# Performance work log

Measured on AMD Instinct MI355X. Metric: run time of the kernel, lower is better.

The kernel has to match this reference:

```python
"""Hybrid diffusion / flow-matching backbone layer over latent tokens with a context prefix.

One trunk layer (DEPTH of them, stacked weights) = two adaLN-modulated residual sub-layers:
  1) parallel token-mixer branches with sigmoid-gated merge (Griffin-style):
     - branch A: multi-head latent attention (DeepSeek-V3 style low-rank q / kv, decoupled
       rotary key with 2-D axial rotary over the latent grid, QK-norm); latent queries attend
       in one softmax to all latent keys + all context keys, context queries attend to context keys.
     - branch B: FNet Fourier mixing: Re(FFT2 over (positions, group channels)) per channel group,
       context and latent as separate sequences, then a linear map.
     One combined input projection feeds both branches and their gates; one output projection.
  2) expert-choice routed SwiGLU mixture of experts (16 experts, capacity factor 2), each
     sample's latent tokens (and each sample's context tokens) routed as their own set.
Inputs:  x (BATCH, SEQ, D_MODEL), c (BATCH, D_MODEL), ctx (BATCH, CTX_LEN, D_MODEL), c_ctx (D_MODEL,)
Output:  latent stream (BATCH, SEQ, D_MODEL)
"""
import jax, jax.numpy as jnp
from jax import lax

D_MODEL = 1024
BATCH = 32
SEQ = 2048
DEPTH = 1

GRID_W = 64
CTX_LEN = 256
MLA_HEADS = 8
QK_NOPE = 64
QK_ROPE = 32
QK_DIM = QK_NOPE + QK_ROPE
V_DIM = 64
Q_LORA = 384
KV_LORA = 256
ROPE_THETA = 10000.0
Q_BLOCK = 128
F_GROUPS = 4
F_GROUP_DIM = 128
D_F = F_GROUPS * F_GROUP_DIM
OFF_Q = 0
OFF_KV = OFF_Q + Q_LORA
OFF_KPE = OFF_KV + KV_LORA
OFF_F = OFF_KPE + QK_ROPE
OFF_GA = OFF_F + D_F
OFF_GB = OFF_GA + D_MODEL
N_IN = OFF_GB + D_MODEL
N_EXPERTS = 16
D_EXPERT = 512
CAPACITY_FACTOR = 2
EPS = 1e-6


def _rms(x, g):
    xf = x.astype(jnp.float32)
    y = xf * lax.rsqrt(jnp.mean(xf * xf, axis=-1, keepdims=True) + EPS)
    return (y * g.astype(jnp.float32)).astype(x.dtype)


def _modulate(h, shift, scale):
    return h * (1.0 + scale) + shift


def _axial_tables(pos_row, pos_col, dtype):
    half = QK_ROPE // 2
    n_freq = half // 2
    inv_freq = 1.0 / (ROPE_THETA ** (jnp.arange(n_freq, dtype=jnp.float32) / n_freq))

    def tab(pos):
        ang = pos.astype(jnp.float32)[:, None] * inv_freq[None, :]
        ang = jnp.concatenate([ang, ang], axis=-1)[None, :, None, :]
        return jnp.cos(ang).astype(dtype), jnp.sin(ang).astype(dtype)

    cr, sr = tab(pos_row)
    cc, scol = tab(pos_col)
    return cr, sr, cc, scol


def _rope_axis(x, cos, sin):
    x1, x2 = jnp.split(x, 2, axis=-1)
    return x * cos + jnp.concatenate([-x2, x1], axis=-1) * sin


def _rope_2d(x, tabs):
    cr, sr, cc, scol = tabs
    xr, xc = jnp.split(x, 2, axis=-1)
    return jnp.concatenate([_rope_axis(xr, cr, sr), _rope_axis(xc, cc, scol)], axis=-1)


def _mla_qkv(p, q_a_g, kv_a_g, w_q_up, w_kv_up, q_g, k_g, tabs):
    """p: combined projection (B, T, N_IN). Returns q, k (B,T,H,QK_DIM), v (B,T,H,V_DIM)."""
    B, T, _ = p.shape
    cq = _rms(p[..., OFF_Q:OFF_KV], q_a_g)
    ckv = _rms(p[..., OFF_KV:OFF_KPE], kv_a_g)
    k_pe = p[..., OFF_KPE:OFF_F]
    q = (cq @ w_q_up).reshape(B, T, MLA_HEADS, QK_DIM)
    kv = (ckv @ w_kv_up).reshape(B, T, MLA_HEADS, QK_NOPE + V_DIM)
    k_nope, v = kv[..., :QK_NOPE], kv[..., QK_NOPE:]
    k = jnp.concatenate([k_nope, jnp.broadcast_to(k_pe[:, :, None, :], (B, T, MLA_HEADS, QK_ROPE))], axis=-1)
    q = _rms(q, q_g)
    k = _rms(k, k_g)
    if tabs is not None:
        q = jnp.concatenate([q[..., :QK_NOPE], _rope_2d(q[..., QK_NOPE:], tabs)], axis=-1)
        k = jnp.concatenate([k[..., :QK_NOPE], _rope_2d(k[..., QK_NOPE:], tabs)], axis=-1)
    return q, k, v


def _attend_dense(q, k, v):
    s = jnp.einsum('bqhd,bkhd->bhqk', q, k, preferred_element_type=jnp.float32) * (QK_DIM ** -0.5)
    pr = jax.nn.softmax(s, axis=-1).astype(v.dtype)
    return jnp.einsum('bhqk,bkhd->bqhd', pr, v)


def _attend_latent(q, k_lat, v_lat, k_ctx, v_ctx):
    """Latent queries: one softmax over all latent keys + all context keys, swept in query blocks."""
    B, T, H, _ = q.shape
    k_all = jnp.concatenate([k_lat, k_ctx], axis=1)
    v_all = jnp.concatenate([v_lat, v_ctx], axis=1)
    nb = T // Q_BLOCK
    qb = jnp.moveaxis(q.reshape(B, nb, Q_BLOCK, H, QK_DIM), 1, 0)
    o = lax.map(lambda qi: _attend_dense(qi, k_all, v_all), qb)
    return jnp.moveaxis(o, 0, 1).reshape(B, T, H * V_DIM)


def _fourier(f):
    """Re(FFT2) over (positions, channels) of each channel group; f (B, T, D_F)."""
    B, T, _ = f.shape
    fg = f.reshape(B, T, F_GROUPS, F_GROUP_DIM).astype(jnp.float32)
    y = jnp.fft.fft2(fg, axes=(1, 3), norm="ortho").real
    return y.reshape(B, T, D_F).astype(f.dtype)


def _expert_choice(h, w_r, w_g, w_u, w_d):
    """Each expert picks its top-C tokens of each sample's set; h (B, T, D)."""
    B, T, D = h.shape
    cap = (CAPACITY_FACTOR * T) // N_EXPERTS
    logits = jnp.einsum('btd,de->bte', h, w_r, preferred_element_type=jnp.float32)
    aff = jax.nn.softmax(logits, axis=-1)
    gate, idx = lax.top_k(jnp.swapaxes(aff, 1, 2), cap)
    xe = jax.vmap(lambda hb, ib: hb[ib])(h, idx)
    a = jnp.einsum('becd,edf->becf', xe, w_g)
    u = jnp.einsum('becd,edf->becf', xe, w_u)
    ye = jnp.einsum('becf,efd->becd', jax.nn.silu(a) * u, w_d) * gate[..., None].astype(h.dtype)
    return jax.vmap(lambda yb, ib: jnp.zeros((T, D), yb.dtype).at[ib.reshape(-1)].add(yb.reshape(-1, D)))(ye, idx)


def _merge(p, attn_o, four_o, w_o_attn, w_fourier, w_out):
    ga = jax.nn.sigmoid(p[..., OFF_GA:OFF_GB])
    gb = jax.nn.sigmoid(p[..., OFF_GB:N_IN])
    return (ga * (attn_o @ w_o_attn) + gb * (four_o @ w_fourier)) @ w_out


def setup_inputs(seed: int = 0) -> dict:
    key = jax.random.key(seed)
    ks = jax.random.split(key, 24)
    L, D = DEPTH, D_MODEL

    def nrm(k, shape, fan_in, mult=1.0):
        return jax.random.normal(k, shape, jnp.float32) * (mult * fan_in ** -0.5)

    def gain(k, shape):
        return 1.0 + 0.02 * jax.random.normal(k, shape, jnp.float32)

    return {
        "x": jax.random.normal(ks[0], (BATCH, SEQ, D), jnp.float32),
        "c": jax.random.normal(ks[1], (BATCH, D), jnp.float32),
        "ctx": jax.random.normal(ks[2], (BATCH, CTX_LEN, D), jnp.float32),
        "c_ctx": 0.5 * jax.random.normal(ks[3], (D,), jnp.float32),
        "w_mod": nrm(ks[4], (L, D, 6 * D), D, 0.5),
        "b_mod": 0.02 * jax.random.normal(ks[5], (L, 6 * D), jnp.float32),
        "norm1_g": gain(ks[6], (L, D)),
        "w_in": nrm(ks[7], (L, D, N_IN), D),
        "q_a_norm_g": gain(ks[8], (L, Q_LORA)),
        "kv_a_norm_g": gain(ks[9], (L, KV_LORA)),
        "w_q_up": nrm(ks[10], (L, Q_LORA, MLA_HEADS * QK_DIM), Q_LORA),
        "w_kv_up": nrm(ks[11], (L, KV_LORA, MLA_HEADS * (QK_NOPE + V_DIM)), KV_LORA),
        "q_norm_g": gain(ks[12], (L, QK_DIM)),
        "k_norm_g": gain(ks[13], (L, QK_DIM)),
        "w_o_attn": nrm(ks[14], (L, MLA_HEADS * V_DIM, D), MLA_HEADS * V_DIM),
        "w_fourier": nrm(ks[15], (L, D_F, D), D_F),
        "w_out": nrm(ks[16], (L, D, D), D),
        "norm2_g": gain(ks[17], (L, D)),
        "w_router": nrm(ks[18], (L, D, N_EXPERTS), D),
        "w_e_gate": nrm(ks[19], (L, N_EXPERTS, D, D_EXPERT), D),
        "w_e_up": nrm(ks[20], (L, N_EXPERTS, D, D_EXPERT), D),
        "w_e_down": nrm(ks[21], (L, N_EXPERTS, D_EXPERT, D), D_EXPERT),
    }


def reference(x, c, ctx, c_ctx, w_mod, b_mod, norm1_g, w_in, q_a_norm_g, kv_a_norm_g,
              w_q_up, w_kv_up, q_norm_g, k_norm_g, w_o_attn, w_fourier, w_out, norm2_g,
              w_router, w_e_gate, w_e_up, w_e_down):
    T = x.shape[1]
    rows = T // GRID_W
    pos_row = jnp.repeat(jnp.arange(rows, dtype=jnp.int32), GRID_W)
    pos_col = jnp.tile(jnp.arange(GRID_W, dtype=jnp.int32), rows)
    tabs = _axial_tables(pos_row, pos_col, x.dtype)
    s_lat = jax.nn.silu(c)
    s_ctx = jax.nn.silu(c_ctx)

    for l in range(DEPTH):
        last = l == DEPTH - 1
        mod_l = (s_lat @ w_mod[l] + b_mod[l])[:, None, :]
        mod_c = s_ctx @ w_mod[l] + b_mod[l]
        sh1, sc1, g1, sh2, sc2, g2 = jnp.split(mod_l, 6, axis=-1)
        csh1, csc1, cg1, csh2, csc2, cg2 = jnp.split(mod_c, 6, axis=-1)

        h = _modulate(_rms(x, norm1_g[l]), sh1, sc1)
        hc = _modulate(_rms(ctx, norm1_g[l]), csh1, csc1)
        p = h @ w_in[l]
        pc = hc @ w_in[l]
        mla_w = (q_a_norm_g[l], kv_a_norm_g[l], w_q_up[l], w_kv_up[l], q_norm_g[l], k_norm_g[l])
        q, k, v = _mla_qkv(p, *mla_w, tabs)
        qc, kc, vc = _mla_qkv(pc, *mla_w, None)
        attn_lat = _attend_latent(q, k, v, kc, vc)
        four_lat = _fourier(p[..., OFF_F:OFF_GA])
        x = x + g1 * _merge(p, attn_lat, four_lat, w_o_attn[l], w_fourier[l], w_out[l])

        if not last:
            B = ctx.shape[0]
            attn_ctx = _attend_dense(qc, kc, vc).reshape(B, CTX_LEN, MLA_HEADS * V_DIM)
            four_ctx = _fourier(pc[..., OFF_F:OFF_GA])
            ctx = ctx + cg1 * _merge(pc, attn_ctx, four_ctx, w_o_attn[l], w_fourier[l], w_out[l])

        moe_w = (w_router[l], w_e_gate[l], w_e_up[l], w_e_down[l])
        h2 = _modulate(_rms(x, norm2_g[l]), sh2, sc2)
        x = x + g2 * _expert_choice(h2, *moe_w)
        if not last:
            hc2 = _modulate(_rms(ctx, norm2_g[l]), csh2, csc2)
            ctx = ctx + cg2 * _expert_choice(hc2, *moe_w)
    return x
```

## Files before the change

kernel.hip:

```cpp
#include <hip/hip_runtime.h>
#include <hip/hip_cooperative_groups.h>
#include <cstdio>
#include <cstring>
#include <cstdint>
namespace cg = cooperative_groups;

#define DI __device__ __forceinline__
typedef unsigned short bf16_t;
typedef short bf16x8 __attribute__((ext_vector_type(8)));
typedef float f32x16 __attribute__((ext_vector_type(16)));
#define MFMA(a, b, c) __builtin_amdgcn_mfma_f32_32x32x16_bf16((a), (b), (c), 0, 0, 0)

constexpr int NB = 32, SEQ = 2048, DM = 1024, NT = NB * SEQ, CTXL = 256, NC = NB * CTXL;
constexpr int NH = 8, QKD = 96, VD = 64, QL = 384, KVL = 256, NKEY = SEQ + CTXL;
constexpr int N_IN = 3232, NINP = 3328;
constexpr int NE = 16, DE = 512, CAP = 256;
constexpr float EPS = 1e-6f;
constexpr int LDQKV = 672, LDCKV = 288;
constexpr int NTH = 512, NWV = 8;
constexpr int SMEM_BYTES = 147456;

struct TJob {
  const float* src; bf16_t* dst; const float* scale;
  int K, ldS, n_off, n_cnt, dst_row0, mode, batch, tiles_n, tile_start, pad0;
// ... 403 lines not shown
    if (hasNext) decode(Ln, tokTileN, ftN);
    f32x16 acc[4][2];
#pragma unroll
    for (int a = 0; a < 4; ++a)
#pragma unroll
      for (int b = 0; b < 2; ++b) acc[a][b] = zero16();
    const bf16_t* Ab = p.WinT + (size_t)ft * 256 * DM;
    const bf16_t* Bb = p.h + (size_t)tokTile * 256 * DM;
    const bf16_t* AbN = p.WinT + (size_t)ftN * 256 * DM;
    const bf16_t* BbN = p.h + (size_t)tokTileN * 256 * DM;
    float dummy = 0.f;
    gemm8x<4, 2, 2, 4, false, 2>(acc, [&](int row) { return Ab + (size_t)row * DM; }, [&](int row) { return Bb + (size_t)row * DM; }, DM, smem, dummy,
                              pre, hasNext, [&](int row) { return AbN + (size_t)row * DM; }, [&](int row) { return BbN + (size_t)row * DM; });
    pre = hasNext;
    char* tile = smem + EPI_OFF;
    bf16_t* base; int ld, c0 = 0, c1 = 32;
    if (lat) {
      const size_t tok0 = (size_t)tokTile * 256;
      if (ft < 3) { base = p.pqkv + tok0 * LDQKV + ft * 256; ld = LDQKV; if (ft == 2) c1 = 20; }
      else if (ft < 5) { base = p.pf + tok0 * 512 + (ft - 3) * 256; ld = 512; }
      else { base = p.pg + tok0 * 2048 + (ft - 5) * 256; ld = 2048; }
    } else {
      const size_t ct0 = (size_t)(tokTile - 256) * 256;
      base = p.pckv + ct0 * LDCKV + ft * 256 - 384; ld = LDCKV;
      if (ft == 1) c0 = 16; else c1 = 20;
    }
    if (ft >= 5) stage_half<4, 2, 4, 0>(acc, tile, 528, [](float v) { return sigmoidf_(v); });
    else stage_half<4, 2, 4, 0>(acc, tile, 528, [](float v) { return v; });
    lds_sync();
    copy_tile(tile, 528, 128, 5, [&](int rl) { return base + (size_t)((rl >> 5) * 64 + (rl & 31)) * ld; }, c0, c1);
    lds_sync();
    if (ft >= 5) stage_half<4, 2, 4, 1>(acc, tile, 528, [](float v) { return sigmoidf_(v); });
    else stage_half<4, 2, 4, 1>(acc, tile, 528, [](float v) { return v; });
    lds_sync();
    copy_tile(tile, 528, 128, 5, [&](int rl) { return base + (size_t)((rl >> 5) * 64 + 32 + (rl & 31)) * ld; }, c0, c1);
  }
}

DI void rope_pair(float& x1, float& x2, const float* tab) { const float c = tab[0], s = tab[1]; const float a = x1 * c - x2 * s, b = x2 * c + x1 * s; x1 = a; x2 = b; }

DI void phase3(const Params& p, char* smem) {
  const int t = tid_(), lane = t & 63, w = t >> 6, r = lane & 31, hh = lane >> 5;
  const int nKV = 288, nQ = 256, nCh = 128;
  const int xcd = blockIdx.x & 7, jl = blockIdx.x >> 3, nl = gridDim.x >> 3;
  for (int it = jl; it < nKV + nQ + nCh; it += nl) {
    if (it < nKV) {
      const int tl_ = it >> 3, hd = it & 7;
      const bool lat = tl_ < 32;
      const bf16_t* Bb; int ldb; const bf16_t* kpeb;
      int b, key0;
      if (lat) { const int tokTile = xcd * 32 + tl_; Bb = p.pqkv + (size_t)tokTile * 256 * LDQKV + QL; ldb = LDQKV; kpeb = p.pqkv + (size_t)tokTile * 256 * LDQKV + 640; b = tokTile >> 3; key0 = (tokTile & 7) * 256; }
      else { const int ct = xcd * 4 + (tl_ - 32); Bb = p.pckv + (size_t)ct * 256 * LDCKV; ldb = LDCKV; kpeb = Bb + 256; b = ct; key0 = SEQ; }
      const bf16_t* Ab = p.WkvT + (size_t)hd * 128 * KVL;
      f32x16 acc[4][1];
#pragma unroll
      for (int a = 0; a < 4; ++a) acc[a][0] = zero16();
      float sumsq = 0.f;
      gemm8<4, 1, 1, 8, true>(acc, [&](int row) { return Ab + (size_t)row * KVL; }, [&](int row) { return Bb + (size_t)row * ldb; }, KVL, smem, sumsq);
      sumsq += __shfl_xor(sumsq, 32);
      const float ra = rsqrtf(sumsq * (1.f / KVL) + EPS);
      const int tl = w * 32 + r;
      const int key = key0 + tl;
      float kp[16];
#pragma unroll
      for (int q = 0; q < 4; ++q) {
        const uint2 u = *(const uint2*)(kpeb + (size_t)tl * ldb + 8 * q + 4 * hh);
        kp[4 * q + 0] = bf_lo(u.x); kp[4 * q + 1] = bf_hi(u.x); kp[4 * q + 2] = bf_lo(u.y); kp[4 * q + 3] = bf_hi(u.y);
      }
      float ss = 0.f;
#pragma unroll
      for (int tm = 0; tm < 4; ++tm)
#pragma unroll
        for (int i = 0; i < 16; ++i) { const float v = acc[tm][0][i] * ra; acc[tm][0][i] = v; if (tm < 2) ss += v * v; }
#pragma unroll
      for (int i = 0; i < 16; ++i) ss += kp[i] * kp[i];
      ss += __shfl_xor(ss, 32);
      const float rk = rsqrtf(ss * (1.f / QKD) + EPS);
#pragma unroll
      for (int i = 0; i < 16; ++i) kp[i] *= rk * p.k_norm_g[64 + crow(i, hh)];
      if (lat) {
        const int pos = key;
        const float* tr = p.ropeTab + ((pos >> 6) * 8 + 4 * hh) * 2;
        const float* tc = p.ropeTab + ((pos & 63) * 8 + 4 * hh) * 2;
#pragma unroll
        for (int i = 0; i < 4; ++i) { rope_pair(kp[i], kp[i + 4], tr + 2 * i); rope_pair(kp[8 + i], kp[12 + i], tc + 2 * i); }
      }
      {
        char* kt_ = smem; char* vt_ = smem + 256 * 208;
        char* kd = kt_ + tl * 208;
#pragma unroll
        for (int tm = 0; tm < 2; ++tm)
#pragma unroll
          for (int q = 0; q < 4; ++q) {
            const int f = tm * 32 + 8 * q + 4 * hh;
            const float4 g = *(const float4*)(p.k_norm_g + f);
            uint2 o; o.x = pk_bf16(acc[tm][0][4 * q] * rk * g.x, acc[tm][0][4 * q + 1] * rk * g.y); o.y = pk_bf16(acc[tm][0][4 * q + 2] * rk * g.z, acc[tm][0][4 * q + 3] * rk * g.w);
            *(uint2*)(kd + f * 2) = o;
          }
#pragma unroll
        for (int q = 0; q < 4; ++q) {
          uint2 o; o.x = pk_bf16(kp[4 * q], kp[4 * q + 1]); o.y = pk_bf16(kp[4 * q + 2], kp[4 * q + 3]);
          *(uint2*)(kd + (64 + 8 * q + 4 * hh) * 2) = o;
        }
#pragma unroll
        for (int tm = 2; tm < 4; ++tm)
#pragma unroll
          for (int i = 0; i < 16; ++i) *(bf16_t*)(vt_ + ((tm - 2) * 32 + crow(i, hh)) * 528 + tl * 2) = f2bf(acc[tm][0][i]);
        lds_sync();
        const int tc_ = tid_();
        bf16_t* Kg = p.K + ((size_t)(b * NH + hd) * NKEY + key0) * QKD;
#pragma unroll
        for (int i = 0; i < 6; ++i) {
          const int id = tc_ + NTH * i, row = id / 12, ch = id % 12;
          *(uint4*)(Kg + row * QKD + ch * 8) = *(const uint4*)(kt_ + row * 208 + ch * 16);
        }
        bf16_t* Vg = p.Vt + (size_t)(b * NH + hd) * VD * NKEY + key0;
#pragma unroll
        for (int i = 0; i < 4; ++i) {
          const int row = (tc_ >> 5) + 16 * i, ch = tc_ & 31;
          *(uint4*)(Vg + (size_t)row * NKEY + ch * 8) = *(const uint4*)(vt_ + row * 528 + ch * 16);
        }
        lds_sync();
      }
    } else if (it < nKV + nQ) {
      const int u = it - nKV;
      const int tokTile = xcd * 32 + (u >> 3), hd = u & 7;
      const bf16_t* Bb = p.pqkv + (size_t)tokTile * 256 * LDQKV;
      const bf16_t* Ab = p.WqT + (size_t)hd * QKD * QL;
      f32x16 acc[3][1];
#pragma unroll
      for (int a = 0; a < 3; ++a) acc[a][0] = zero16();
      float sumsq = 0.f;
      gemm8<3, 1, 1, 8, true>(acc, [&](int row) { return Ab + (size_t)row * QL; }, [&](int row) { return Bb + (size_t)row * LDQKV; }, QL, smem, sumsq);
      sumsq += __shfl_xor(sumsq, 32);
      const float ra = rsqrtf(sumsq * (1.f / QL) + EPS);
      const int tl = w * 32 + r;
      const int b = tokTile >> 3, pos = (tokTile & 7) * 256 + tl;
      float ss = 0.f;
#pragma unroll
      for (int tm = 0; tm < 3; ++tm)
#pragma unroll
        for (int i = 0; i < 16; ++i) { const float v = acc[tm][0][i] * ra; acc[tm][0][i] = v; ss += v * v; }
      ss += __shfl_xor(ss, 32);
      const float rh = rsqrtf(ss * (1.f / QKD) + EPS);
#pragma unroll
      for (int tm = 0; tm < 3; ++tm)
#pragma unroll
        for (int q = 0; q < 4; ++q) {
          const float4 g = *(const float4*)(p.q_norm_g + tm * 32 + 8 * q + 4 * hh);
          acc[tm][0][4 * q] *= rh * g.x; acc[tm][0][4 * q + 1] *= rh * g.y; acc[tm][0][4 * q + 2] *= rh * g.z; acc[tm][0][4 * q + 3] *= rh * g.w;
        }
      {
        const float* tr = p.ropeTab + ((pos >> 6) * 8 + 4 * hh) * 2;
        const float* tc = p.ropeTab + ((pos & 63) * 8 + 4 * hh) * 2;
#pragma unroll
        for (int i = 0; i < 4; ++i) {
          float a0 = acc[2][0][i], a1 = acc[2][0][i + 4], c0 = acc[2][0][8 + i], c1 = acc[2][0][12 + i];
          rope_pair(a0, a1, tr + 2 * i); rope_pair(c0, c1, tc + 2 * i);
          acc[2][0][i] = a0; acc[2][0][i + 4] = a1; acc[2][0][8 + i] = c0; acc[2][0][12 + i] = c1;
        }
      }
      const float qs = 0.10206207261596575f * 1.4426950408889634f;
      {
        char* qd = smem + tl * 208;
#pragma unroll
        for (int tm = 0; tm < 3; ++tm)
#pragma unroll
          for (int q = 0; q < 4; ++q) {
            uint2 o; o.x = pk_bf16(acc[tm][0][4 * q] * qs, acc[tm][0][4 * q + 1] * qs); o.y = pk_bf16(acc[tm][0][4 * q + 2] * qs, acc[tm][0][4 * q + 3] * qs);
            *(uint2*)(qd + (tm * 32 + 8 * q + 4 * hh) * 2) = o;
          }
        lds_sync();
        const int tc_ = tid_();
        bf16_t* Qg = p.Q + ((size_t)(b * NH + hd) * SEQ + (tokTile & 7) * 256) * QKD;
#pragma unroll
        for (int i = 0; i < 6; ++i) {
          const int id = tc_ + NTH * i, row = id / 12, ch = id % 12;
          *(uint4*)(Qg + row * QKD + ch * 8) = *(const uint4*)(smem + row * 208 + ch * 16);
        }
        lds_sync();
      }
    } else {
      const int u = it - nKV - nQ;
      const int tt = u & 7, g = (u >> 3) & 3, b = xcd * 4 + (u >> 5);
      const bf16_t* Tb = p.chanT;
      const bf16_t* Fb = p.pf + (size_t)(b * SEQ + tt * 256) * 512 + g * 128;
      f32x16 acc[4][2];
#pragma unroll
      for (int a = 0; a < 4; ++a)
#pragma unroll
        for (int c = 0; c < 2; ++c) acc[a][c] = zero16();
      float dummy = 0.f;
      gemm8<4, 2, 2, 4, false>(acc, [&](int row) { return Fb + (size_t)row * 512; }, [&](int row) { return Tb + (size_t)row * 128; }, 128, smem, dummy);
      stage_tile<4, 2, 2, 4>(acc, smem, 528, [](float v) { return v; });
      lds_sync();
      bf16_t* dst0 = p.ABt + ((size_t)(b * 512 + g * 128)) * 4096 + tt * 256;
      copy_tile(smem, 528, 256, 5, [&](int row) { return dst0 + (size_t)(row & 127) * 4096 + (row >> 7) * 2048; }, 0, 32);
      lds_sync();
    }
  }
}

DI void attn_item(const Params& p, int it, char* smem) {
  const int t = tid_(), lane = t & 63, w = t >> 6, r = lane & 31, hh = lane >> 5;
  const int qt = it & 7, bh = it >> 3;
  constexpr int KROW = 208, VROW = 136, KBYTES = 64 * KROW, STAGE = KBYTES + 64 * VROW;
  const bf16_t* Kb = p.K + (size_t)bh * NKEY * QKD;
  const bf16_t* Vb = p.Vt + (size_t)bh * VD * NKEY;
  const int qpos = qt * 256 + w * 32 + r;
  const bf16_t* Qp = p.Q + ((size_t)bh * SEQ + qpos) * QKD + hh * 8;
  bf16x8 qf[6];
#pragma unroll
  for (int c = 0; c < 6; ++c) qf[c] = *(const bf16x8*)(Qp + c * 16);
  f32x16 o[2]; o[0] = zero16(); o[1] = zero16();
  float gk = 0.f;
  for (int f = 0; f < QKD; ++f) gk = fmaxf(gk, fabsf(p.k_norm_g[f]));
  float qss = 0.f;
#pragma unroll
  for (int c = 0; c < 6; ++c) {
    const uint4 u = __builtin_bit_cast(uint4, qf[c]);
    const float e0 = bf_lo(u.x), e1 = bf_hi(u.x), e2 = bf_lo(u.y), e3 = bf_hi(u.y), e4 = bf_lo(u.z), e5 = bf_hi(u.z), e6 = bf_lo(u.w), e7 = bf_hi(u.w);
    qss += e0 * e0 + e1 * e1 + e2 * e2 + e3 * e3 + e4 * e4 + e5 * e5 + e6 * e6 + e7 * e7;
  }
  qss += __shfl_xor(qss, 32);
  const float negC = -(sqrtf(qss) * gk * 9.797959f * 1.01f);
  f32x16 sinit;
#pragma unroll
  for (int i = 0; i < 16; ++i) sinit[i] = negC;
  float lrun = 0.f;
  const int kid0 = t, kid1 = (t & 255) + 512;
  const bool k1v = t < 256;
  const int kgo0 = (kid0 / 12) * QKD + (kid0 % 12) * 8, kgo1 = (kid1 / 12) * QKD + (kid1 % 12) * 8;
  const int klo0 = (kid0 / 12) * KROW + (kid0 % 12) * 16, klo1 = (kid1 / 12) * KROW + (kid1 % 12) * 16;
  const int vgo0 = (t >> 3) * NKEY + (t & 7) * 8;
  const int vlo0 = KBYTES + (t >> 3) * VROW + (t & 7) * 16;
  uint4 rk0, rk1, rv0;
  rk0 = *(const uint4*)(Kb + kgo0); rk1 = *(const uint4*)(Kb + kgo1);
  rv0 = *(const uint4*)(Vb + vgo0);
  SB_;
#define ATT_STORE(base) do { \
    *(uint4*)((base) + klo0) = rk0; if (k1v) *(uint4*)((base) + klo1) = rk1; \
    { uint2* d = (uint2*)((base) + vlo0); d[0] = make_uint2(rv0.x, rv0.y); d[1] = make_uint2(rv0.z, rv0.w); } } while (0)
  ATT_STORE(smem);
  __syncthreads();
  constexpr int NKT = NKEY / 64;
  for (int kt = 0; kt < NKT; ++kt) {
    const char* cur = smem + (kt & 1) * STAGE;
    const bool more = kt + 1 < NKT;
    if (more) {
      const bf16_t* kn = Kb + (size_t)(kt + 1) * 64 * QKD; const bf16_t* vn = Vb + (kt + 1) * 64;
      rk0 = *(const uint4*)(kn + kgo0); rk1 = *(const uint4*)(kn + kgo1);
      rv0 = *(const uint4*)(vn + vgo0);
    }
    SB_;
    f32x16 s[2];
#pragma unroll
    for (int t2 = 0; t2 < 2; ++t2) {
      const char* kp = cur + (t2 * 32 + r) * KROW + hh * 16;
      { const bf16x8 kf = *(const bf16x8*)(kp); s[t2] = MFMA(kf, qf[0], sinit); }
#pragma unroll
      for (int c = 1; c < 6; ++c) { const bf16x8 kf = *(const bf16x8*)(kp + c * 32); s[t2] = MFMA(kf, qf[c], s[t2]); }
    }
    SB_;
    float ls = 0.f;
#pragma unroll
    for (int t2 = 0; t2 < 2; ++t2)
#pragma unroll
      for (int i = 0; i < 16; ++i) { const float e = __builtin_amdgcn_exp2f(s[t2][i]); s[t2][i] = e; ls += e; }
    lrun += ls;
    SB_;
#pragma unroll
    for (int t2 = 0; t2 < 2; ++t2)
#pragma unroll
      for (int s2 = 0; s2 < 2; ++s2) {
        uint4 pu;
        pu.x = pk_bf16(s[t2][8 * s2 + 0], s[t2][8 * s2 + 1]); pu.y = pk_bf16(s[t2][8 * s2 + 2], s[t2][8 * s2 + 3]);
        pu.z = pk_bf16(s[t2][8 * s2 + 4], s[t2][8 * s2 + 5]); pu.w = pk_bf16(s[t2][8 * s2 + 6], s[t2][8 * s2 + 7]);
        const bf16x8 pb = __builtin_bit_cast(bf16x8, pu);
#pragma unroll
        for (int vt = 0; vt < 2; ++vt) {
          const char* vp = cur + KBYTES + (vt * 32 + r) * VROW + (t2 * 32 + 16 * s2 + 4 * hh) * 2;
          const uint2 lo = *(const uint2*)(vp), hi = *(const uint2*)(vp + 16);
          uint4 vu; vu.x = lo.x; vu.y = lo.y; vu.z = hi.x; vu.w = hi.y;
          o[vt] = MFMA(__builtin_bit_cast(bf16x8, vu), pb, o[vt]);
        }
      }
    SB_;
    if (more) { char* nxt = smem + ((kt + 1) & 1) * STAGE; ATT_STORE(nxt); }
    __syncthreads();
  }
  lrun += __shfl_xor(lrun, 32);
  const float inv = 1.f / lrun;
  const int b = bh >> 3, hd = bh & 7;
  bf16_t* od = p.attn_o + (size_t)(b * SEQ + qpos) * 512 + hd * 64;
#pragma unroll
  for (int vt = 0; vt < 2; ++vt)
#pragma unroll
    for (int q = 0; q < 4; ++q) {
      uint2 ou; ou.x = pk_bf16(o[vt][4 * q] * inv, o[vt][4 * q + 1] * inv); ou.y = pk_bf16(o[vt][4 * q + 2] * inv, o[vt][4 * q + 3] * inv);
      *(uint2*)(od + vt * 32 + 8 * q + 4 * hh) = ou;
    }
}

DI void phase4(const Params& p, char* smem) {
  const int t = tid_(), lane = t & 63, w = t >> 6, r = lane & 31, hh = lane >> 5;
  const int nDft = 64, nAlt = 4, nAtt = 256;
  const int xcd = blockIdx.x & 7, jl = blockIdx.x >> 3, nl = gridDim.x >> 3;
  for (int it = jl; it < nDft + nAlt + nAtt; it += nl) {
    if (it < nDft) {
      const int bl = it >> 4, rem = it & 15, ct = rem >> 3, kt = rem & 7, b = xcd * 4 + bl;
      const int wm = w & 3, wn = w >> 2;
      const bf16_t* Ab = p.ABt + (size_t)(b * 512 + ct * 256) * 4096;
      const bf16_t* Cb = p.posM + (size_t)kt * 128 * 2048;
      const bf16_t* Sb = p.posM + (size_t)(1152 + kt * 128) * 2048;
      f32x16 acc1[2][2], acc2[2][2];
#pragma unroll
      for (int a = 0; a < 2; ++a)
#pragma unroll
        for (int c = 0; c < 2; ++c) { acc1[a][c] = zero16(); acc2[a][c] = zero16(); }
      float dummy = 0.f;
      gemm8s3(acc1, [&](int row) { return Ab + (size_t)row * 4096; }, [&](int row) { return Cb + (size_t)row * 2048; }, 2048, smem);
      gemm8s3(acc2, [&](int row) { return Ab + (size_t)row * 4096 + 2048; }, [&](int row) { return Sb + (size_t)row * 2048; }, 2048, smem);
      const float sc = 1.f / 512.f;
#pragma unroll
      for (int tm = 0; tm < 2; ++tm)
#pragma unroll
        for (int tn = 0; tn < 2; ++tn) {
          const int kpos = kt * 128 + wn * 64 + tn * 32 + r;
          const int moff = ct * 256 + wm * 64 + tm * 32 + 4 * hh;
          if (kpos <= 1024) {
            bf16_t* d = p.four_o + (size_t)(b * SEQ + kpos) * 512 + moff;
#pragma unroll
            for (int q = 0; q < 4; ++q) {
              uint2 ou; ou.x = pk_bf16((acc1[tm][tn][4 * q] - acc2[tm][tn][4 * q]) * sc, (acc1[tm][tn][4 * q + 1] - acc2[tm][tn][4 * q + 1]) * sc);
              ou.y = pk_bf16((acc1[tm][tn][4 * q + 2] - acc2[tm][tn][4 * q + 2]) * sc, (acc1[tm][tn][4 * q + 3] - acc2[tm][tn][4 * q + 3]) * sc);
              *(uint2*)(d + 8 * q) = ou;
            }
          }
          if (kpos >= 1 && kpos <= 1023) {
            bf16_t* d = p.four_o + (size_t)(b * SEQ + 2048 - kpos) * 512 + moff;
#pragma unroll
            for (int q = 0; q < 4; ++q) {
              uint2 ou; ou.x = pk_bf16((acc1[tm][tn][4 * q] + acc2[tm][tn][4 * q]) * sc, (acc1[tm][tn][4 * q + 1] + acc2[tm][tn][4 * q + 1]) * sc);
              ou.y = pk_bf16((acc1[tm][tn][4 * q + 2] + acc2[tm][tn][4 * q + 2]) * sc, (acc1[tm][tn][4 * q + 3] + acc2[tm][tn][4 * q + 3]) * sc);
              *(uint2*)(d + 8 * q) = ou;
            }
          }
        }
    } else if (it < nDft + nAlt) {
      const int b = xcd * 4 + (it - nDft);
      for (int m = w; m < 512; m += NWV) {
        const bf16_t* rowp = p.ABt + (size_t)(b * 512 + m) * 4096 + lane * 8;
        float sacc = 0.f;
#pragma unroll
        for (int i = 0; i < 4; ++i) {
          const uint4 u = *(const uint4*)(rowp + 512 * i);
          sacc += (bf_lo(u.x) - bf_hi(u.x)) + (bf_lo(u.y) - bf_hi(u.y)) + (bf_lo(u.z) - bf_hi(u.z)) + (bf_lo(u.w) - bf_hi(u.w));
        }
        sacc = wave_sum(sacc);
        if (lane == 0) p.four_o[(size_t)(b * SEQ + 1024) * 512 + m] = f2bf(sacc * (1.f / 512.f));
      }
    } else {
      attn_item(p, xcd * 256 + (it - nDft - nAlt), smem);
    }
  }
}

DI void phase5(const Params& p, char* smem) {
  const int t = tid_();
  const int xcd = blockIdx.x & 7, jl = blockIdx.x >> 3, nl = gridDim.x >> 3;
  for (int L = jl; L < 256; L += nl) {
    const int tokTile = xcd * 64 + (L >> 5) * 8 + (L & 7), nt = (L >> 3) & 3;
    f32x16 acc1[2][2], acc2[2][2];
#pragma unroll
    for (int a = 0; a < 2; ++a)
#pragma unroll
      for (int c = 0; c < 2; ++c) { acc1[a][c] = zero16(); acc2[a][c] = zero16(); }
    float dummy = 0.f;
    {
      const bf16_t* Ab = p.WoT + (size_t)nt * 256 * 512; const bf16_t* Bb = p.attn_o + (size_t)tokTile * 128 * 512;
      gemm8s3(acc1, [&](int row) { return Ab + (size_t)row * 512; }, [&](int row) { return Bb + (size_t)row * 512; }, 512, smem);
    }
    {
      const bf16_t* Ab = p.WfT + (size_t)nt * 256 * 512; const bf16_t* Bb = p.four_o + (size_t)tokTile * 128 * 512;
      gemm8s3(acc2, [&](int row) { return Ab + (size_t)row * 512; }, [&](int row) { return Bb + (size_t)row * 512; }, 512, smem);
    }
    {
      char* t1 = smem; char* t2 = smem + 128 * 528;
      const int ch = t & 31, r0 = t >> 5;
      stage_tile<2, 2, 4, 2>(acc1, t1, 528, [](float v) { return v; });
      stage_tile<2, 2, 4, 2>(acc2, t2, 528, [](float v) { return v; });
      lds_sync();
#pragma unroll
      for (int hb = 0; hb < 2; ++hb) {
        uint4 gav[4], gbv[4];
#pragma unroll
        for (int i = 0; i < 4; ++i) {
          const size_t tok = (size_t)tokTile * 128 + r0 + 16 * (hb * 4 + i);
          gav[i] = *(const uint4*)(p.pg + tok * 2048 + nt * 256 + ch * 8); gbv[i] = *(const uint4*)(p.pg + tok * 2048 + 1024 + nt * 256 + ch * 8);
        }
#pragma unroll
        for (int i = 0; i < 4; ++i) {
          const int row = r0 + 16 * (hb * 4 + i);
          const size_t tok = (size_t)tokTile * 128 + row;
          const uint4 u1 = *(const uint4*)(t1 + row * 528 + ch * 16), u2 = *(const uint4*)(t2 + row * 528 + ch * 16);
          const uint4 ga = gav[i], gb = gbv[i];
          uint4 o;
          o.x = pk_bf16(bf_lo(ga.x) * bf_lo(u1.x) + bf_lo(gb.x) * bf_lo(u2.x), bf_hi(ga.x) * bf_hi(u1.x) + bf_hi(gb.x) * bf_hi(u2.x));
          o.y = pk_bf16(bf_lo(ga.y) * bf_lo(u1.y) + bf_lo(gb.y) * bf_lo(u2.y), bf_hi(ga.y) * bf_hi(u1.y) + bf_hi(gb.y) * bf_hi(u2.y));
          o.z = pk_bf16(bf_lo(ga.z) * bf_lo(u1.z) + bf_lo(gb.z) * bf_lo(u2.z), bf_hi(ga.z) * bf_hi(u1.z) + bf_hi(gb.z) * bf_hi(u2.z));
          o.w = pk_bf16(bf_lo(ga.w) * bf_lo(u1.w) + bf_lo(gb.w) * bf_lo(u2.w), bf_hi(ga.w) * bf_hi(u1.w) + bf_hi(gb.w) * bf_hi(u2.w));
          *(uint4*)(p.m + tok * DM + nt * 256 + ch * 8) = o;
        }
      }
      lds_sync();
    }
  }
}

DI void phase6(const Params& p, char* smem) {
  const int t = tid_(), lane = t & 63, w = t >> 6, r = lane & 31, hh = lane >> 5;
  const int wm = w & 1, wn = w >> 1;
  const int xcd = blockIdx.x & 7, jl = blockIdx.x >> 3, nl = gridDim.x >> 3;
  for (int L = jl; L < 128; L += nl) {
    const int tokTile = xcd * 32 + (L >> 5) * 8 + (L & 7), nt = (L >> 3) & 3;
    f32x16 acc[4][2];
#pragma unroll
    for (int a = 0; a < 4; ++a)
#pragma unroll
      for (int c = 0; c < 2; ++c) acc[a][c] = zero16();
    float dummy = 0.f;
    const bf16_t* Wb = p.WoutT + (size_t)nt * 256 * DM; const bf16_t* Mb = p.m + (size_t)tokTile * 256 * DM;
    gemm8<4, 2, 2, 4, false>(acc, [&](int row) { return Wb + (size_t)row * DM; }, [&](int row) { return Mb + (size_t)row * DM; }, DM, smem, dummy);
    const int tc_ = tid_();
    const int ch = tc_ & 63, r0 = tc_ >> 6;
    const float4 g = *(const float4*)(p.mod + (tokTile >> 3) * 6144 + 2048 + nt * 256 + ch * 4);
#pragma unroll
    for (int tn = 0; tn < 2; ++tn) {
      const size_t obase = ((size_t)tokTile * 256 + tn * 32) * DM + nt * 256 + ch * 4;
#pragma unroll
      for (int tm = 0; tm < 4; ++tm) {
        char* d = smem + (wn * 32 + r) * 1040 + (wm * 128 + tm * 32 + 4 * hh) * 4;
#pragma unroll
        for (int q = 0; q < 4; ++q) *(float4*)(d + 32 * q) = make_float4(acc[tm][tn][4 * q], acc[tm][tn][4 * q + 1], acc[tm][tn][4 * q + 2], acc[tm][tn][4 * q + 3]);
      }
      lds_sync();
#pragma unroll
      for (int hb = 0; hb < 2; ++hb) {
        float4 xv[8];
#pragma unroll
        for (int i = 0; i < 8; ++i) {
          const int row = r0 + 8 * (hb * 8 + i);
          xv[i] = *(const float4*)(p.x + obase + (size_t)((row >> 5) * 64 + (row & 31)) * DM);
        }
#pragma unroll
        for (int i = 0; i < 8; ++i) {
          const int row = r0 + 8 * (hb * 8 + i);
          const float4 a = *(const float4*)(smem + row * 1040 + ch * 16);
          uint2 ob; ob.x = pk_bf16(xv[i].x + g.x * a.x, xv[i].y + g.y * a.y); ob.y = pk_bf16(xv[i].z + g.z * a.z, xv[i].w + g.w * a.w);
          *(uint2*)(p.x1b + obase + (size_t)((row >> 5) * 64 + (row & 31)) * DM) = ob;
        }
      }
      lds_sync();
    }
  }
}

DI void phase7(const Params& p, char* smem) {
  const int t = tid_(), lane = t & 63, w = t >> 6;
  float* wr = (float*)smem;
  for (int idx = t; idx < DM * NE; idx += NTH) { const int d = idx >> 4, e = idx & 15; wr[e * DM + d] = p.w_router[idx]; }
  __syncthreads();
  const int gw = blockIdx.x * NWV + w, nw = gridDim.x * NWV;
  auto router = [&](const float4 (&v)[4], int R) {
    asm volatile("" ::: "memory");
    float a[16];
#pragma unroll
    for (int e = 0; e < 16; ++e) {
      float s = 0.f;
#pragma unroll
      for (int i = 0; i < 4; ++i) { const float4 wv = *(const float4*)(wr + e * DM + lane * 4 + 256 * i); s += v[i].x * wv.x + v[i].y * wv.y + v[i].z * wv.z + v[i].w * wv.w; }
      a[e] = s;
      if ((e & 3) == 3) __builtin_amdgcn_sched_barrier(0);
    }
    float a8[8], a4[4], a2[2], a1;
    {
      const bool up = lane & 32;
#pragma unroll
      for (int j = 0; j < 8; ++j) { const float send = up ? a[j] : a[j + 8]; const float keep = up ? a[j + 8] : a[j]; a8[j] = keep + __shfl_xor(send, 32); }
    }
    {
      const bool up = lane & 16;
#pragma unroll
      for (int j = 0; j < 4; ++j) { const float send = up ? a8[j] : a8[j + 4]; const float keep = up ? a8[j + 4] : a8[j]; a4[j] = keep + __shfl_xor(send, 16); }
    }
    {
      const bool up = lane & 8;
#pragma unroll
      for (int j = 0; j < 2; ++j) { const float send = up ? a4[j] : a4[j + 2]; const float keep = up ? a4[j + 2] : a4[j]; a2[j] = keep + __shfl_xor(send, 8); }
    }
    {
      const bool up = lane & 4;
      const float send = up ? a2[0] : a2[1]; const float keep = up ? a2[1] : a2[0]; a1 = keep + __shfl_xor(send, 4);
    }
    a1 += __shfl_xor(a1, 2);
    a1 += __shfl_xor(a1, 1);
    float mx = a1;
#pragma unroll
    for (int o = 4; o <= 32; o <<= 1) mx = fmaxf(mx, __shfl_xor(mx, o));
    const float ex = __expf(a1 - mx);
    float sm = ex;
#pragma unroll
    for (int o = 4; o <= 32; o <<= 1) sm += __shfl_xor(sm, o);
    if ((lane & 3) == 0) {
      const int e = (lane >> 2) & 15;
      p.aff[((size_t)((R >> 11) * NE + e)) * SEQ + (R & 2047)] = ex / sm;
    }
  };
  for (int R0 = gw; R0 < NT; R0 += 2 * nw) {
    const int R1 = R0 + nw;
    const bool has1 = R1 < NT;
    const bf16_t* src0 = p.x1b + (size_t)R0 * DM;
    const bf16_t* src1 = p.x1b + (size_t)(has1 ? R1 : R0) * DM;
    const float* md0 = p.mod + (R0 >> 11) * 6144;
    const float* md1 = p.mod + ((has1 ? R1 : R0) >> 11) * 6144;
    float4 v0[4], v1[4]; float s0 = 0.f, s1 = 0.f;
#pragma unroll
    for (int i = 0; i < 4; ++i) {
      const uint2 u0 = *(const uint2*)(src0 + lane * 4 + 256 * i), u1 = *(const uint2*)(src1 + lane * 4 + 256 * i);
      v0[i] = make_float4(bf_lo(u0.x), bf_hi(u0.x), bf_lo(u0.y), bf_hi(u0.y)); v1[i] = make_float4(bf_lo(u1.x), bf_hi(u1.x), bf_lo(u1.y), bf_hi(u1.y));
    }
#pragma unroll
    for (int i = 0; i < 4; ++i) { s0 += v0[i].x * v0[i].x + v0[i].y * v0[i].y + v0[i].z * v0[i].z + v0[i].w * v0[i].w; s1 += v1[i].x * v1[i].x + v1[i].y * v1[i].y + v1[i].z * v1[i].z + v1[i].w * v1[i].w; }
    s0 = wave_sum(s0); s1 = wave_sum(s1);
    const float r0 = rsqrtf(s0 * (1.f / DM) + EPS), r1 = rsqrtf(s1 * (1.f / DM) + EPS);
#pragma unroll
    for (int i = 0; i < 4; ++i) {
      const int d = lane * 4 + 256 * i;
      const float4 g = *(const float4*)(p.norm2_g + d);
      {
        const float4 sh = *(const float4*)(md0 + 3072 + d), sc = *(const float4*)(md0 + 4096 + d);
        v0[i].x = v0[i].x * r0 * g.x * (1.f + sc.x) + sh.x; v0[i].y = v0[i].y * r0 * g.y * (1.f + sc.y) + sh.y;
        v0[i].z = v0[i].z * r0 * g.z * (1.f + sc.z) + sh.z; v0[i].w = v0[i].w * r0 * g.w * (1.f + sc.w) + sh.w;
        uint2 o; o.x = pk_bf16(v0[i].x, v0[i].y); o.y = pk_bf16(v0[i].z, v0[i].w);
        *(uint2*)(p.h2 + (size_t)R0 * DM + d) = o;
      }
      if (has1) {
        const float4 sh = *(const float4*)(md1 + 3072 + d), sc = *(const float4*)(md1 + 4096 + d);
        v1[i].x = v1[i].x * r1 * g.x * (1.f + sc.x) + sh.x; v1[i].y = v1[i].y * r1 * g.y * (1.f + sc.y) + sh.y;
        v1[i].z = v1[i].z * r1 * g.z * (1.f + sc.z) + sh.z; v1[i].w = v1[i].w * r1 * g.w * (1.f + sc.w) + sh.w;
        uint2 o; o.x = pk_bf16(v1[i].x, v1[i].y); o.y = pk_bf16(v1[i].z, v1[i].w);
        *(uint2*)(p.h2 + (size_t)R1 * DM + d) = o;
      }
    }
    SB_;
    router(v0, R0);
    SB_;
    if (has1) router(v1, R1);
    SB_;
  }
}

DI void phase8(const Params& p) {
  const int t_ = tid_(); const int lane = t_ & 63, w = t_ >> 6;
  const int gw = w * gridDim.x + blockIdx.x, nw = gridDim.x * NWV;
  for (int pr = gw; pr < NB * NE; pr += nw) {
    const float* a = p.aff + (size_t)pr * SEQ;
    unsigned u[32];
#pragma unroll
    for (int q = 0; q < 32; ++q) u[q] = __float_as_uint(a[q * 64 + lane]);
    unsigned thr = 0;
    for (int bit = 30; bit >= 0; --bit) {
      const unsigned cand = thr | (1u << bit);
      int cnt = 0;
#pragma unroll
      for (int q = 0; q < 32; ++q) cnt += __popcll(__ballot(u[q] >= cand));
      if (cnt >= CAP) thr = cand;
    }
    int ngt = 0;
#pragma unroll
    for (int q = 0; q < 32; ++q) ngt += __popcll(__ballot(u[q] > thr));
    int cgt = 0, ceq = 0;
    int* io = p.idx + pr * CAP; float* go = p.gate + pr * CAP;
    int* iv = p.inv + (size_t)pr * SEQ;
#pragma unroll
    for (int q = 0; q < 32; ++q) {
      const bool gt = u[q] > thr, eq = u[q] == thr;
      const unsigned long long mg = __ballot(gt), me = __ballot(eq);
      const unsigned long long below = (1ull << lane) - 1ull;
      int myslot = -1;
      if (gt) { const int s = cgt + __popcll(mg & below); io[s] = q * 64 + lane; go[s] = __uint_as_float(u[q]); myslot = s; }
      if (eq) { const int s = ngt + ceq + __popcll(me & below); if (s < CAP) { io[s] = q * 64 + lane; go[s] = __uint_as_float(u[q]); myslot = s; } }
      iv[q * 64 + lane] = myslot;
      cgt += __popcll(mg); ceq += __popcll(me);
    }
  }
}

DI void phase9(const Params& p, char* smem) {
  const int t = tid_(), lane = t & 63, w = t >> 6, r = lane & 31, hh = lane >> 5;
  const int wm = w & 1, wn = w >> 1;
  const int xcd = blockIdx.x & 7, jl = blockIdx.x >> 3, nl = gridDim.x >> 3;
  auto decode = [&](int L, int& e, int& ft, int& b) { e = xcd * 2 + (L >> 7); const int rem = L & 127; ft = (rem >> 3) & 3; b = (rem >> 5) * 8 + (rem & 7); };
  bool pre = false;
  for (int L = jl; L < 256; L += nl) {
    int e, ft, b, eN = 0, ftN = 0, bN = 0;
    decode(L, e, ft, b);
    const int Ln = L + nl; const bool hasNext = Ln < 256;
    if (hasNext) decode(Ln, eN, ftN, bN);
    const int be = b * NE + e;
    const bf16_t* Ab = p.WguT + ((size_t)e * 1024 + ft * 256) * DM;
    const int* ib = p.idx + be * CAP;
    const bf16_t* hb = p.h2 + (size_t)b * SEQ * DM;
    const bf16_t* AbN = p.WguT + ((size_t)eN * 1024 + ftN * 256) * DM;
    const int* ibN = p.idx + (bN * NE + eN) * CAP;
    const bf16_t* hbN = p.h2 + (size_t)bN * SEQ * DM;
    f32x16 acc[4][2];
#pragma unroll
    for (int a = 0; a < 4; ++a)
#pragma unroll
      for (int c = 0; c < 2; ++c) acc[a][c] = zero16();
    float dummy = 0.f;
    gemm8x<4, 2, 2, 4, false, 2>(acc, [&](int row) { return Ab + (size_t)row * DM; }, [&](int row) { return hb + (size_t)ib[row] * DM; }, DM, smem, dummy,
                              pre, hasNext, [&](int row) { return AbN + (size_t)row * DM; }, [&](int row) { return hbN + (size_t)ibN[row] * DM; });
    pre = hasNext;
    char* tile = smem + EPI_OFF;
#pragma unroll
    for (int tn = 0; tn < 2; ++tn)
#pragma unroll
      for (int pr = 0; pr < 2; ++pr) {
        char* d = tile + (wn * 64 + tn * 32 + r) * 272 + (wm * 64 + pr * 32 + 4 * hh) * 2;
#pragma unroll
        for (int q = 0; q < 4; ++q) {
          float v[4];
#pragma unroll
          for (int j = 0; j < 4; ++j) { const float g = acc[2 * pr][tn][4 * q + j], uu = acc[2 * pr + 1][tn][4 * q + j]; v[j] = g * sigmoidf_(g) * uu; }
          uint2 ou; ou.x = pk_bf16(v[0], v[1]); ou.y = pk_bf16(v[2], v[3]);
          *(uint2*)(d + 16 * q) = ou;
        }
      }
    lds_sync();
    bf16_t* hd_ = p.hmid + (size_t)be * CAP * DE + ft * 128;
    copy_tile(tile, 272, 256, 4, [&](int row) { return hd_ + (size_t)row * DE; }, 0, 16);
  }
}

DI void phase10(const Params& p, char* smem) {
  const int xcd = blockIdx.x & 7, jl = blockIdx.x >> 3, nl = gridDim.x >> 3;
  for (int L = jl; L < 512; L += nl) {
    const int e = xcd * 2 + (L >> 8), rem = L & 255, nt = (rem >> 3) & 3, st = (rem >> 5) & 1, b = (rem >> 6) * 8 + (rem & 7);
    const int be = b * NE + e;
    const bf16_t* Hb = p.hmid + ((size_t)be * CAP + st * 128) * DE;
    const bf16_t* Wb = p.WdT + ((size_t)e * DM + nt * 256) * DE;
    f32x16 acc[2][2];
#pragma unroll
    for (int a = 0; a < 2; ++a)
#pragma unroll
      for (int c = 0; c < 2; ++c) acc[a][c] = zero16();
    gemm8s3(acc, [&](int row) { return Wb + (size_t)row * DE; }, [&](int row) { return Hb + (size_t)row * DE; }, DE, smem);
    stage_tile<2, 2, 4, 2>(acc, smem, 528, [](float v) { return v; });
    lds_sync();
    bf16_t* yb = p.Y + ((size_t)be * CAP + st * 128) * DM + nt * 256;
    copy_tile(smem, 528, 128, 5, [&](int row) { return yb + (size_t)row * DM; }, 0, 32);
    lds_sync();
  }
}
// ... 166 lines not shown
```

Measured before the change: 3.344 ms.

## Process 64 queries per wave in attention to halve K/V tile loads

Adds an attention work item in which each wave handles two 32-query groups (512 queries per block) against shared 64-key K/V tiles in LDS. This halves the number of attention items and the K/V global and LDS traffic per query. The cost is double the accumulator and score registers per wave, which may reduce occupancy. Phase 4 dispatch is updated to use 128 items per XCD group.

```diff
diff --git a/kernel.hip b/kernel.hip
--- a/kernel.hip
+++ b/kernel.hip
@@ -729,9 +729,112 @@
     }
 }
 
+DI void attn_item64(const Params& p, int it, char* smem) {
+  const int t = tid_(), lane = t & 63, w = t >> 6, r = lane & 31, hh = lane >> 5;
+  const int qt = it & 3, bh = it >> 2;
+  constexpr int KROW = 208, VROW = 136, KBYTES = 64 * KROW, STAGE = KBYTES + 64 * VROW;
+  const bf16_t* Kb = p.K + (size_t)bh * NKEY * QKD;
+  const bf16_t* Vb = p.Vt + (size_t)bh * VD * NKEY;
+  const int qposa = qt * 512 + w * 64 + r, qposb = qposa + 32;
+  const bf16_t* Qa = p.Q + ((size_t)bh * SEQ + qposa) * QKD + hh * 8;
+  bf16x8 qfa[6], qfb[6];
+#pragma unroll
+  for (int c = 0; c < 6; ++c) { qfa[c] = *(const bf16x8*)(Qa + c * 16); qfb[c] = *(const bf16x8*)(Qa + 32 * QKD + c * 16); }
+  f32x16 oa[2], ob[2]; oa[0] = zero16(); oa[1] = zero16(); ob[0] = zero16(); ob[1] = zero16();
+  float gk = 0.f;
+  for (int f = 0; f < QKD; ++f) gk = fmaxf(gk, fabsf(p.k_norm_g[f]));
+  float qsa = 0.f, qsb = 0.f;
+#pragma unroll
+  for (int c = 0; c < 6; ++c) {
+    const uint4 u = __builtin_bit_cast(uint4, qfa[c]), v = __builtin_bit_cast(uint4, qfb[c]);
+    qsa += bf_lo(u.x) * bf_lo(u.x) + bf_hi(u.x) * bf_hi(u.x) + bf_lo(u.y) * bf_lo(u.y) + bf_hi(u.y) * bf_hi(u.y) + bf_lo(u.z) * bf_lo(u.z) + bf_hi(u.z) * bf_hi(u.z) + bf_lo(u.w) * bf_lo(u.w) + bf_hi(u.w) * bf_hi(u.w);
+    qsb += bf_lo(v.x) * bf_lo(v.x) + bf_hi(v.x) * bf_hi(v.x) + bf_lo(v.y) * bf_lo(v.y) + bf_hi(v.y) * bf_hi(v.y) + bf_lo(v.z) * bf_lo(v.z) + bf_hi(v.z) * bf_hi(v.z) + bf_lo(v.w) * bf_lo(v.w) + bf_hi(v.w) * bf_hi(v.w);
+  }
+  qsa += __shfl_xor(qsa, 32); qsb += __shfl_xor(qsb, 32);
+  const float negC = -(sqrtf(fmaxf(qsa, qsb)) * gk * 9.797959f * 1.01f);
+  f32x16 sinit;
+#pragma unroll
+  for (int i = 0; i < 16; ++i) sinit[i] = negC;
+  float la = 0.f, lb = 0.f;
+  const int kid0 = t, kid1 = (t & 255) + 512;
+  const bool k1v = t < 256;
+  const int kgo0 = (kid0 / 12) * QKD + (kid0 % 12) * 8, kgo1 = (kid1 / 12) * QKD + (kid1 % 12) * 8;
+  const int klo0 = (kid0 / 12) * KROW + (kid0 % 12) * 16, klo1 = (kid1 / 12) * KROW + (kid1 % 12) * 16;
+  const int vgo0 = (t >> 3) * NKEY + (t & 7) * 8;
+  const int vlo0 = KBYTES + (t >> 3) * VROW + (t & 7) * 16;
+  uint4 rk0, rk1, rv0;
+  rk0 = *(const uint4*)(Kb + kgo0); rk1 = *(const uint4*)(Kb + kgo1);
+  rv0 = *(const uint4*)(Vb + vgo0);
+  SB_;
+#define ATT64_STORE(base) do { \
+    *(uint4*)((base) + klo0) = rk0; if (k1v) *(uint4*)((base) + klo1) = rk1; \
+    { uint2* d = (uint2*)((base) + vlo0); d[0] = make_uint2(rv0.x, rv0.y); d[1] = make_uint2(rv0.z, rv0.w); } } while (0)
+  ATT64_STORE(smem);
+  __syncthreads();
+  constexpr int NKT = NKEY / 64;
+  for (int kt = 0; kt < NKT; ++kt) {
+    const char* cur = smem + (kt & 1) * STAGE;
+    const bool more = kt + 1 < NKT;
+    if (more) {
+      const bf16_t* kn = Kb + (size_t)(kt + 1) * 64 * QKD; const bf16_t* vn = Vb + (kt + 1) * 64;
+      rk0 = *(const uint4*)(kn + kgo0); rk1 = *(const uint4*)(kn + kgo1);
+      rv0 = *(const uint4*)(vn + vgo0);
+    }
+    SB_;
+#pragma unroll
+    for (int t2 = 0; t2 < 2; ++t2) {
+      const char* kp = cur + (t2 * 32 + r) * KROW + hh * 16;
+      f32x16 sa, sb;
+      { const bf16x8 kf = *(const bf16x8*)(kp); sa = MFMA(kf, qfa[0], sinit); sb = MFMA(kf, qfb[0], sinit); }
+#pragma unroll
+      for (int c = 1; c < 6; ++c) { const bf16x8 kf = *(const bf16x8*)(kp + c * 32); sa = MFMA(kf, qfa[c], sa); sb = MFMA(kf, qfb[c], sb); }
+      SB_;
+      float lsa = 0.f, lsb = 0.f;
+#pragma unroll
+      for (int i = 0; i < 16; ++i) { const float e = __builtin_amdgcn_exp2f(sa[i]); sa[i] = e; lsa += e; const float f = __builtin_amdgcn_exp2f(sb[i]); sb[i] = f; lsb += f; }
+      la += lsa; lb += lsb;
+      SB_;
+#pragma unroll
+      for (int s2 = 0; s2 < 2; ++s2) {
+        uint4 pu, pv;
+        pu.x = pk_bf16(sa[8 * s2 + 0], sa[8 * s2 + 1]); pu.y = pk_bf16(sa[8 * s2 + 2], sa[8 * s2 + 3]); pu.z = pk_bf16(sa[8 * s2 + 4], sa[8 * s2 + 5]); pu.w = pk_bf16(sa[8 * s2 + 6], sa[8 * s2 + 7]);
+        pv.x = pk_bf16(sb[8 * s2 + 0], sb[8 * s2 + 1]); pv.y = pk_bf16(sb[8 * s2 + 2], sb[8 * s2 + 3]); pv.z = pk_bf16(sb[8 * s2 + 4], sb[8 * s2 + 5]); pv.w = pk_bf16(sb[8 * s2 + 6], sb[8 * s2 + 7]);
+        const bf16x8 pa_ = __builtin_bit_cast(bf16x8, pu), pb_ = __builtin_bit_cast(bf16x8, pv);
+#pragma unroll
+        for (int vt = 0; vt < 2; ++vt) {
+          const char* vp = cur + KBYTES + (vt * 32 + r) * VROW + (t2 * 32 + 16 * s2 + 4 * hh) * 2;
+          const uint2 lo = *(const uint2*)(vp), hi = *(const uint2*)(vp + 16);
+          uint4 vu; vu.x = lo.x; vu.y = lo.y; vu.z = hi.x; vu.w = hi.y;
+          const bf16x8 vf = __builtin_bit_cast(bf16x8, vu);
+          oa[vt] = MFMA(vf, pa_, oa[vt]);
+          ob[vt] = MFMA(vf, pb_, ob[vt]);
+        }
+      }
+      SB_;
+    }
+    SB_;
+    if (more) { char* nxt = smem + ((kt + 1) & 1) * STAGE; ATT64_STORE(nxt); }
+    __syncthreads();
+  }
+  la += __shfl_xor(la, 32); lb += __shfl_xor(lb, 32);
+  const float inva = 1.f / la, invb = 1.f / lb;
+  const int b = bh >> 3, hd = bh & 7;
+  bf16_t* oda = p.attn_o + (size_t)(b * SEQ + qposa) * 512 + hd * 64;
+  bf16_t* odb = oda + (size_t)32 * 512;
+#pragma unroll
+  for (int vt = 0; vt < 2; ++vt)
+#pragma unroll
+    for (int q = 0; q < 4; ++q) {
+      uint2 ou; ou.x = pk_bf16(oa[vt][4 * q] * inva, oa[vt][4 * q + 1] * inva); ou.y = pk_bf16(oa[vt][4 * q + 2] * inva, oa[vt][4 * q + 3] * inva);
+      *(uint2*)(oda + vt * 32 + 8 * q + 4 * hh) = ou;
+      uint2 ov; ov.x = pk_bf16(ob[vt][4 * q] * invb, ob[vt][4 * q + 1] * invb); ov.y = pk_bf16(ob[vt][4 * q + 2] * invb, ob[vt][4 * q + 3] * invb);
+      *(uint2*)(odb + vt * 32 + 8 * q + 4 * hh) = ov;
+    }
+}
+
 DI void phase4(const Params& p, char* smem) {
   const int t = tid_(), lane = t & 63, w = t >> 6, r = lane & 31, hh = lane >> 5;
-  const int nDft = 64, nAlt = 4, nAtt = 256;
+  const int nDft = 64, nAlt = 4, nAtt = 128;
   const int xcd = blockIdx.x & 7, jl = blockIdx.x >> 3, nl = gridDim.x >> 3;
   for (int it = jl; it < nDft + nAlt + nAtt; it += nl) {
     if (it < nDft) {
@@ -788,7 +891,7 @@
         if (lane == 0) p.four_o[(size_t)(b * SEQ + 1024) * 512 + m] = f2bf(sacc * (1.f / 512.f));
       }
     } else {
-      attn_item(p, xcd * 256 + (it - nDft - nAlt), smem);
+      attn_item64(p, xcd * 128 + (it - nDft - nAlt), smem);
     }
   }
 }
```

New measurement: 3.241 ms. 3.1% less time.
